# Kernel tuning notes

Measured on AMD Instinct MI355X. Metric: run time of the kernel, lower is better.

The kernel has to match this reference:

```python
import math
import jax, jax.numpy as jnp
from jax import lax

D_MODEL = 1024
BATCH = 8
SEQ = 8192
DEPTH = 2
DEC_BATCH = 32
DEC_SEQ = 2048

HEAD_DIM = 64
A_Q_HEADS = 8
A_KV_HEADS = 2
A_GROUP = A_Q_HEADS // A_KV_HEADS
WINDOW = 128
BLOCK = 128
B_HEADS = 4
ATTN_HEADS = A_Q_HEADS + B_HEADS
NUM_BUCKETS = 32
MAX_DISTANCE = 128
C_WIDTH = 512
D_WIDTH = 512
SHORT_CONV = 3
CONF_CONV = 31
FFN_HIDDEN = ((8 * D_MODEL // 3 + 255) // 256) * 256
EPS = 1e-6

A_Q_W = A_Q_HEADS * HEAD_DIM
A_KV_W = A_KV_HEADS * HEAD_DIM
B_QK_W = B_HEADS * 2 * HEAD_DIM
B_V_W = B_HEADS * 2 * HEAD_DIM
ATTN_IN = A_Q_W + 2 * A_KV_W + 2 * B_QK_W + B_V_W
ATTN_OUT = A_Q_W + B_V_W
ATTN_SPLITS = [A_Q_W, A_Q_W + A_KV_W, A_Q_W + 2 * A_KV_W,
               A_Q_W + 2 * A_KV_W + B_QK_W, A_Q_W + 2 * A_KV_W + 2 * B_QK_W]
CONV_IN = 3 * C_WIDTH + 2 * D_WIDTH
CONV_OUT = C_WIDTH + D_WIDTH
N_EVEN = (DEPTH + 1) // 2
N_ODD = DEPTH // 2


def rms_norm(x, g):
    xf = x.astype(jnp.float32)
    y = xf * lax.rsqrt(jnp.mean(xf * xf, axis=-1, keepdims=True) + EPS) * g.astype(jnp.float32)
    return y.astype(x.dtype)


def layer_norm(x, g, b):
    xf = x.astype(jnp.float32)
    mu = jnp.mean(xf, axis=-1, keepdims=True)
    xc = xf - mu
    var = jnp.mean(xc * xc, axis=-1, keepdims=True)
    y = xc * lax.rsqrt(var + EPS) * g.astype(jnp.float32) + b.astype(jnp.float32)
    return y.astype(x.dtype)


def rel_bucket(rel):
    half = NUM_BUCKETS // 2
    max_exact = half // 2
    n = jnp.abs(rel)
    large = max_exact + (jnp.log(jnp.maximum(n, 1).astype(jnp.float32) / max_exact)
                         / math.log(MAX_DISTANCE / max_exact) * (half - max_exact)).astype(jnp.int32)
    large = jnp.minimum(large, half - 1)
    return jnp.where(rel > 0, half, 0) + jnp.where(n < max_exact, n, large)


def depthwise_conv(x, w):
    width, ch = w.shape
    return lax.conv_general_dilated(
        x, w[:, None, :].astype(x.dtype), window_strides=(1,),
        padding=[(width // 2, width // 2)],
        dimension_numbers=('NWC', 'WIO', 'NWC'), feature_group_count=ch)


def windowed_gqa(q, k, v, bias_table, sink):
    bsz, s_len = q.shape[0], q.shape[1]
    nb = s_len // BLOCK
    qb = q.reshape(bsz, nb, BLOCK, A_KV_HEADS, A_GROUP, HEAD_DIM)

    def band(t):
        tp = jnp.pad(t, ((0, 0), (BLOCK, BLOCK), (0, 0), (0, 0)))
        tp = tp.reshape(bsz, nb + 2, BLOCK, A_KV_HEADS, HEAD_DIM)
        return jnp.concatenate([tp[:, :-2], tp[:, 1:-1], tp[:, 2:]], axis=2)

    kb, vb = band(k), band(v)
    rel = (jnp.arange(3 * BLOCK)[None, :] - BLOCK) - jnp.arange(BLOCK)[:, None]
    bias = bias_table[rel_bucket(rel)].astype(jnp.float32)
    bias = bias.transpose(2, 0, 1).reshape(A_KV_HEADS, A_GROUP, BLOCK, 3 * BLOCK)
    key_pos = jnp.arange(nb)[:, None] * BLOCK - BLOCK + jnp.arange(3 * BLOCK)[None, :]
    valid = (key_pos >= 0) & (key_pos < s_len)
    mask = (jnp.abs(rel) <= WINDOW)[None, :, :] & valid[:, None, :]
    s = jnp.einsum('bnqhgd,bnkhd->bnhgqk', qb, kb).astype(jnp.float32) * (HEAD_DIM ** -0.5) + bias
    s = jnp.where(mask[None, :, None, None], s, -1e30)
    sk = sink.astype(jnp.float32).reshape(A_KV_HEADS, A_GROUP)[None, None, :, :, None, None]
    m = jnp.maximum(jnp.max(s, axis=-1, keepdims=True), sk)
    e = jnp.exp(s - m)
    p = e / (jnp.sum(e, axis=-1, keepdims=True) + jnp.exp(sk - m))
    o = jnp.einsum('bnhgqk,bnkhd->bnqhgd', p.astype(v.dtype), vb)
    return o.reshape(bsz, s_len, A_Q_HEADS * HEAD_DIM)


def differential_attention(q, k, v, bias_table, lam, subln_g, layer):
    bsz, s_len = q.shape[0], q.shape[1]
    nb = s_len // BLOCK
    lam_init = 0.8 - 0.6 * math.exp(-0.3 * layer)
    lf = lam.astype(jnp.float32)
    lam_full = jnp.exp(jnp.sum(lf[0] * lf[1])) - jnp.exp(jnp.sum(lf[2] * lf[3])) + lam_init
    k_pos = jnp.arange(s_len)
    qblocks = q.reshape(bsz, nb, BLOCK, B_HEADS, 2, HEAD_DIM).transpose(1, 0, 2, 3, 4, 5)

    def block(args):
        qblk, n = args
        q_pos = n * BLOCK + jnp.arange(BLOCK)
        bias = bias_table[rel_bucket(k_pos[None, :] - q_pos[:, None])].astype(jnp.float32)
        bias = bias.transpose(2, 0, 1)[None, :, None]
        s = jnp.einsum('bqhcd,bkhcd->bhcqk', qblk, k).astype(jnp.float32) * (HEAD_DIM ** -0.5) + bias
        p = jax.nn.softmax(s, axis=-1)
        p = p[:, :, 0] - lam_full * p[:, :, 1]
        return jnp.einsum('bhqk,bkhe->bqhe', p.astype(v.dtype), v)

    o = lax.map(block, (qblocks, jnp.arange(nb)))
    o = o.transpose(1, 0, 2, 3, 4).reshape(bsz, s_len, B_HEADS, 2 * HEAD_DIM)
    o = rms_norm(o, subln_g) * (1.0 - lam_init)
    return o.reshape(bsz, s_len, B_HEADS * 2 * HEAD_DIM)


def attention_mixer(h, w_in, w_out, a_qn, a_kn, a_sink, b_qn, b_kn, b_lam, b_subln, rel_bias, layer):
    bsz, s_len, _ = h.shape
    proj = h @ w_in
    qa, ka, va, qb, kb, vb = jnp.split(proj, ATTN_SPLITS, axis=-1)
    qa = rms_norm(qa.reshape(bsz, s_len, A_Q_HEADS, HEAD_DIM), a_qn)
    ka = rms_norm(ka.reshape(bsz, s_len, A_KV_HEADS, HEAD_DIM), a_kn)
    va = va.reshape(bsz, s_len, A_KV_HEADS, HEAD_DIM)
    ya = windowed_gqa(qa, ka, va, rel_bias[:, :A_Q_HEADS], a_sink)
    qb = rms_norm(qb.reshape(bsz, s_len, B_HEADS, 2, HEAD_DIM), b_qn)
    kb = rms_norm(kb.reshape(bsz, s_len, B_HEADS, 2, HEAD_DIM), b_kn)
    vb = vb.reshape(bsz, s_len, B_HEADS, 2 * HEAD_DIM)
    yb = differential_attention(qb, kb, vb, rel_bias[:, A_Q_HEADS:], b_lam, b_subln, layer)
    return jnp.concatenate([ya, yb], axis=-1) @ w_out


def conv_mixer(h, w_in, w_out, sc_w, dw_w, dw_b, ln_g, ln_b):
    proj = h @ w_in
    gb, gc, xc, conf = jnp.split(proj, [C_WIDTH, 2 * C_WIDTH, 3 * C_WIDTH], axis=-1)
    yc = gb * depthwise_conv(gc * xc, sc_w)
    a, gate = jnp.split(conf, 2, axis=-1)
    u = a * jax.nn.sigmoid(gate)
    u = depthwise_conv(u, dw_w) + dw_b
    u = jax.nn.silu(layer_norm(u, ln_g, ln_b))
    return jnp.concatenate([yc, u], axis=-1) @ w_out


def swiglu(h, w_gate, w_up, w_down):
    return (jax.nn.silu(h @ w_gate) * (h @ w_up)) @ w_down


def encoder_trunk(x, rel_bias, mix_norm, ffn_norm, w_gate, w_up, w_down,
                  attn_w_in, attn_w_out, a_q_norm, a_k_norm, a_sink,
                  b_q_norm, b_k_norm, b_lambda, b_subln,
                  conv_w_in, conv_w_out, short_conv_w, conf_dw_w, conf_dw_b, conf_ln_g, conf_ln_b):
    for l in range(DEPTH):
        i = l // 2
        h = rms_norm(x, mix_norm[l])
        if l % 2 == 0:
            mix = attention_mixer(h, attn_w_in[i], attn_w_out[i], a_q_norm[i], a_k_norm[i], a_sink[i],
                                  b_q_norm[i], b_k_norm[i], b_lambda[i], b_subln[i], rel_bias, l)
        else:
            mix = conv_mixer(h, conv_w_in[i], conv_w_out[i], short_conv_w[i], conf_dw_w[i],
                             conf_dw_b[i], conf_ln_g[i], conf_ln_b[i])
        x = x + mix
        x = x + swiglu(rms_norm(x, ffn_norm[l]), w_gate[l], w_up[l], w_down[l])
    return x


def setup_inputs(seed: int = 0) -> dict:
    key = jax.random.key(seed)
    ks = jax.random.split(key, 24)
    f32 = jnp.float32
    nrm = lambda k, shape, scale: jax.random.normal(k, shape, f32) * scale
    gain = lambda k, shape: 1.0 + 0.05 * jax.random.normal(k, shape, f32)
    return {
        "x_prompt": nrm(ks[0], (BATCH, SEQ, D_MODEL), 1.0),
        "x_sample": nrm(ks[1], (DEC_BATCH, DEC_SEQ, D_MODEL), 1.0),
        "rel_bias": nrm(ks[2], (NUM_BUCKETS, ATTN_HEADS), 0.5),
        "mix_norm": gain(ks[3], (DEPTH, D_MODEL)),
        "ffn_norm": gain(ks[4], (DEPTH, D_MODEL)),
        "w_gate": nrm(ks[5], (DEPTH, D_MODEL, FFN_HIDDEN), D_MODEL ** -0.5),
        "w_up": nrm(ks[6], (DEPTH, D_MODEL, FFN_HIDDEN), D_MODEL ** -0.5),
        "w_down": nrm(ks[7], (DEPTH, FFN_HIDDEN, D_MODEL), FFN_HIDDEN ** -0.5),
        "attn_w_in": nrm(ks[8], (N_EVEN, D_MODEL, ATTN_IN), D_MODEL ** -0.5),
        "attn_w_out": nrm(ks[9], (N_EVEN, ATTN_OUT, D_MODEL), ATTN_OUT ** -0.5),
        "a_q_norm": gain(ks[10], (N_EVEN, HEAD_DIM)),
        "a_k_norm": gain(ks[11], (N_EVEN, HEAD_DIM)),
        "a_sink": nrm(ks[12], (N_EVEN, A_Q_HEADS), 0.5),
        "b_q_norm": gain(ks[13], (N_EVEN, HEAD_DIM)),
        "b_k_norm": gain(ks[14], (N_EVEN, HEAD_DIM)),
        "b_lambda": nrm(ks[15], (N_EVEN, 4, HEAD_DIM), 0.1),
        "b_subln": gain(ks[16], (N_EVEN, 2 * HEAD_DIM)),
        "conv_w_in": nrm(ks[17], (N_ODD, D_MODEL, CONV_IN), D_MODEL ** -0.5),
        "conv_w_out": nrm(ks[18], (N_ODD, CONV_OUT, D_MODEL), CONV_OUT ** -0.5),
        "short_conv_w": nrm(ks[19], (N_ODD, SHORT_CONV, C_WIDTH), SHORT_CONV ** -0.5),
        "conf_dw_w": nrm(ks[20], (N_ODD, CONF_CONV, D_WIDTH), CONF_CONV ** -0.5),
        "conf_dw_b": nrm(ks[21], (N_ODD, D_WIDTH), 0.02),
        "conf_ln_g": gain(ks[22], (N_ODD, D_WIDTH)),
        "conf_ln_b": nrm(ks[23], (N_ODD, D_WIDTH), 0.02),
    }


def reference(x_prompt, x_sample, rel_bias, mix_norm, ffn_norm, w_gate, w_up, w_down,
              attn_w_in, attn_w_out, a_q_norm, a_k_norm, a_sink,
              b_q_norm, b_k_norm, b_lambda, b_subln,
              conv_w_in, conv_w_out, short_conv_w, conf_dw_w, conf_dw_b, conf_ln_g, conf_ln_b):
    y_prompt = encoder_trunk(x_prompt, rel_bias, mix_norm, ffn_norm, w_gate, w_up, w_down,
                             attn_w_in, attn_w_out, a_q_norm, a_k_norm, a_sink,
                             b_q_norm, b_k_norm, b_lambda, b_subln,
                             conv_w_in, conv_w_out, short_conv_w, conf_dw_w, conf_dw_b, conf_ln_g, conf_ln_b)
    y_sample = encoder_trunk(x_sample, rel_bias, mix_norm, ffn_norm, w_gate, w_up, w_down,
                             attn_w_in, attn_w_out, a_q_norm, a_k_norm, a_sink,
                             b_q_norm, b_k_norm, b_lambda, b_subln,
                             conv_w_in, conv_w_out, short_conv_w, conf_dw_w, conf_dw_b, conf_ln_g, conf_ln_b)
    return (y_prompt, y_sample)
```

## Files before the change

### kernel.hip

```cpp
#include <hip/hip_runtime.h>
#include <hip/hip_cooperative_groups.h>
#include <cstdio>
#include <cstdint>
namespace cg = cooperative_groups;
#ifndef PROBE_ATT
#define PROBE_ATT 1
#endif
#ifndef MK_N_LAUNCHES
#define MK_N_LAUNCHES 1
#endif
namespace pg8 {
#define PG8_LAS __attribute__((address_space(3)))
typedef unsigned short bf16_t;
typedef short bf16x8 __attribute__((ext_vector_type(8)));
typedef float f32x4 __attribute__((ext_vector_type(4)));
typedef unsigned u32x4 __attribute__((ext_vector_type(4)));
constexpr int BM = 256, BK = 64, HALF = 128, HTB = HALF * BK * 2  , STAGE_BYTES = 8 * HTB, NXCD = 8, WGM = 8;

__host__ __device__ __forceinline__ int lds_byte(int r, int c) { const int st = (r >> 4) * 2 + (c >> 5), rr = r & 15, cc = c & 31, ob = rr * 64 + cc * 2; return st * 1024 + (ob ^ (((ob >> 9) & 1) << 5)); }
__host__ __device__ __forceinline__ void stage_rc(int b, int& R, int& C) { const int st = b / 1024, sb = b % 1024, swz = sb ^ (((sb >> 9) & 1) << 5); R = (st >> 1) * 16 + swz / 64; C = (st & 1) * 32 + (swz % 64) / 2; }
__host__ __device__ __forceinline__ int perm32(int rho) { const int n = rho >> 4, i = rho & 15; return 8 * (i >> 2) + 4 * n + (i & 3); }

struct Unit { int pm, pn; };
struct Gemm { const bf16_t* A; const bf16_t* Bt; int M, N, K; };
// ... 263 lines not shown
    }
    for (;;) {
        const bool has_next = S.next(ui + 1, nxt);
        const char* nA = has_next ? (const char*)g.A + (size_t)nxt.pm * tstep : cA; const char* nB = has_next ? (const char*)g.Bt + (size_t)nxt.pn * tstep : cB;
        for (int t = 0; t < nt; t += 2) {
            const bool last = (t == nt - 2);
            const char* a1 = cA + (size_t)(t + 1) * kstep;
            const char* a2 = last ? nA : cA + (size_t)(t + 2) * kstep; const char* b2 = last ? nB : cB + (size_t)(t + 2) * kstep;
            const char* a3 = a2 + kstep; const char* b3 = b2 + kstep;
            if (last && has_next) S.a_ready(nxt);
            if constexpr (SP2) {
            PG8_LDB(B0, 0, 0); PG8_LDB(B1, 0, 1); PG8_SCHED; PG8_LDA(At, 0, 0); PG8_STAGE(PG8_SA(1, 1), a1 + hstep, voffA);
            PG8_WAIT_V(8); PG8_WAIT_L(0); PG8_BAR; PG8_MMA(0, 0, At, B0); PG8_MMA(0, 1, At, B1); PG8_BAR; PG8_SCHED;
            PG8_LDA(At, 0, 1); PG8_STAGE(PG8_SB(0, 0), b2, voffB); PG8_STAGE(PG8_SB(0, 1), b2 + hstep, voffB); PG8_STAGE(PG8_SA(0, 0), a2, voffA);
            PG8_WAIT_V(8); PG8_WAIT_L(0); PG8_BAR; PG8_MMA(1, 0, At, B0); PG8_MMA(1, 1, At, B1); PG8_BAR; PG8_SCHED;
            PG8_LDB(B0, 1, 0); PG8_LDB(B1, 1, 1); PG8_SCHED; PG8_LDA(At, 1, 0); PG8_STAGE(PG8_SA(0, 1), a2 + hstep, voffA);
            PG8_WAIT_V(8); PG8_WAIT_L(0); PG8_BAR; PG8_MMA(0, 0, At, B0); PG8_MMA(0, 1, At, B1); PG8_BAR; PG8_SCHED;
            PG8_LDA(At, 1, 1); PG8_STAGE(PG8_SB(1, 0), b3, voffB); PG8_STAGE(PG8_SB(1, 1), b3 + hstep, voffB); PG8_STAGE(PG8_SA(1, 0), a3, voffA);
            PG8_WAIT_V(8); PG8_WAIT_L(0); PG8_BAR; PG8_MMA(1, 0, At, B0); PG8_MMA(1, 1, At, B1); PG8_BAR; PG8_SCHED;
            } else {
            PG8_LDB(B0, 0, 0); PG8_SCHED; PG8_LDA(At, 0, 0); PG8_STAGE(PG8_SA(1, 1), a1 + hstep, voffA);
            PG8_WAIT_L(8); PG8_BAR; PG8_WAIT_L(0); PG8_MMA(0, 0, At, B0); PG8_BAR; PG8_SCHED;
            PG8_LDB(B1, 0, 1); PG8_STAGE(PG8_SB(0, 0), b2, voffB);
            PG8_BAR; PG8_WAIT_L(0); PG8_MMA(0, 1, At, B1); PG8_BAR;
            PG8_LDA(At, 0, 1); PG8_STAGE(PG8_SA(0, 0), a2, voffA);
            PG8_BAR; PG8_WAIT_L(0); PG8_MMA(1, 0, At, B0); PG8_BAR; PG8_SCHED;
            PG8_STAGE(PG8_SB(0, 1), b2 + hstep, voffB);
            PG8_WAIT_V(6); PG8_BAR; PG8_MMA(1, 1, At, B1); PG8_BAR;
            PG8_LDB(B0, 1, 0); PG8_SCHED; PG8_LDA(At, 1, 0); PG8_STAGE(PG8_SA(0, 1), a2 + hstep, voffA);
            PG8_WAIT_L(8); PG8_BAR; PG8_WAIT_L(0); PG8_MMA(0, 0, At, B0); PG8_BAR; PG8_SCHED;
            PG8_LDB(B1, 1, 1); PG8_STAGE(PG8_SB(1, 0), b3, voffB);
            PG8_BAR; PG8_WAIT_L(0); PG8_MMA(0, 1, At, B1); PG8_BAR;
            PG8_LDA(At, 1, 1); PG8_STAGE(PG8_SA(1, 0), a3, voffA);
            PG8_BAR; PG8_WAIT_L(0); PG8_MMA(1, 0, At, B0); PG8_BAR; PG8_SCHED;
            PG8_STAGE(PG8_SB(1, 1), b3 + hstep, voffB);
            PG8_WAIT_V(6); PG8_BAR; PG8_MMA(1, 1, At, B1); PG8_BAR;
            }
        }
        if constexpr (ALIGN_EPI) { if (wr == 0) PG8_BAR; }
        if constexpr (!Epi::AFTER_DRAIN) { E(acc, cur, wr, wc, fr, fq); S.done(cur); }
        if (!has_next) break;
#pragma unroll
        for (int a = 0; a < 2; ++a)
#pragma unroll
            for (int b = 0; b < 2; ++b)
#pragma unroll
                for (int m = 0; m < 4; ++m)
#pragma unroll
                    for (int n = 0; n < 2; ++n) acc[a][b][m][n] = (f32x4){0.f, 0.f, 0.f, 0.f};
        cur = nxt; cA = nA; cB = nB; ++ui;
        if constexpr (ALIGN_EPI) { if (wr == 1) PG8_BAR; }
    }
    PG8_WAIT_V(0);
    if constexpr (!ALIGN_EPI) { if (wr == 0) PG8_BAR; }
    PG8_BAR;
    if constexpr (Epi::AFTER_DRAIN) { E.fused(acc, cur, wr, wc, fr, fq, lds, wid, lane); S.done(cur); }
#undef PG8_SA
#undef PG8_SB
#undef PG8_STAGE
#undef PG8_LDA
#undef PG8_LDB
#undef PG8_MMA
#undef PG8_WAIT_V
#undef PG8_WAIT_L
#undef PG8_BAR
#undef PG8_SCHED
}
}
namespace att {
using pg8::bf16_t; using pg8::bf16x8; using pg8::f32x4; using pg8::u32x4; using pg8::u32x2; using pg8::cvt_pk_bf16; using pg8::QKW; using pg8::VT_PITCH;
typedef float f32x16 __attribute__((ext_vector_type(16)));
#define ALAS __attribute__((address_space(3)))
constexpr int OFF_K0 = 0, OFF_K1 = 8192, OFF_V = 16384, STAGE = 32768, NSTG = 4, OFF_LUT = NSTG * STAGE;
constexpr int ATT_LDS = OFF_LUT + 12 * 260 * 4;
__device__ __forceinline__ int pi32(int r) { return (r & ~12) | ((r & 4) << 1) | ((r & 8) >> 1); }
__device__ __forceinline__ int t5_bucket(int rel) {
    const int n = rel < 0 ? -rel : rel;
    int b = n < 8 ? n : (n < 12 ? 8 : n < 16 ? 9 : n < 23 ? 10 : n < 32 ? 11 : n < 46 ? 12 : n < 64 ? 13 : n < 91 ? 14 : 15);
    return b + (rel > 0 ? 16 : 0);
}

__device__ __forceinline__ void glds16(const void* gsrc, unsigned lds_dst) { unsigned keep;
    asm volatile("s_mov_b32 %0, m0\n\ts_mov_b32 m0, %2\n\ts_nop 0\n\tglobal_load_lds_dwordx4 %1, off\n\ts_mov_b32 m0, %0" : "=&s"(keep) : "v"(gsrc), "s"(lds_dst) : "memory"); }
template <int N> __device__ __forceinline__ void wait_bar() { asm volatile("s_waitcnt vmcnt(%0) lgkmcnt(0)\n\ts_barrier" :: "n"(N) : "memory"); }

template <bool WIN>
__device__ __forceinline__ void attn_unit(ALAS unsigned char* lds, const bf16_t* __restrict__ QK, const bf16_t* __restrict__ VT, bf16_t* __restrict__ Y,
                                          const float* __restrict__ rel_bias, const float* __restrict__ sinkp, const float* __restrict__ subln, float lam,
                                          int seq_base, int S, int q0, int hsel) {
    constexpr float LOG2E = 1.4426950408889634f;
    constexpr int NDB = WIN ? 2 : 4;
    const int tid = threadIdx.x, lane = tid & 63, l31 = lane & 31, hi = lane >> 5;
    const int wid = __builtin_amdgcn_readfirstlane(tid >> 6), half = wid >> 2, wq = wid & 3;
    const int qw = q0 + 32 * wq;
    int qcol, kcol0, kcol1, vrow0, bhead;
    if (WIN) { qcol = (2 * hsel + half) * 64; kcol0 = 512 + (hsel >> 1) * 64; kcol1 = kcol0; vrow0 = (hsel >> 1) * 64; bhead = 2 * hsel; }
    else { qcol = 640 + (2 * hsel + half) * 64; kcol0 = 1152 + (2 * hsel) * 64; kcol1 = kcol0 + 64; vrow0 = 128 + hsel * 128; bhead = 8 + hsel; }
    const ALAS float* lut = (const ALAS float*)(lds + OFF_LUT) + (WIN ? (bhead + half) : bhead) * 260;

    const int t_lo = WIN ? (q0 >= 128 ? (q0 - 128) / 64 : 0) : 0;
    const int t_hi = WIN ? ((q0 + 256) / 64 < S / 64 ? (q0 + 256) / 64 : S / 64) : S / 64;
    const int NT = t_hi - t_lo;
    const unsigned ldsb = (unsigned)(uintptr_t)lds;
    const int drow = 8 * wid + (lane >> 3), dch = (lane & 7) ^ ((4 * wid + (lane >> 4)) & 7);
    const bf16_t* kg = QK + ((size_t)((seq_base >> 6) + t_lo) * 26 * 64 + drow) * 64 + dch * 8 + kcol0 * 64;
    const bf16_t* vg = VT + ((size_t)((seq_base >> 6) + t_lo) * 640 + vrow0 + drow) * 64 + dch * 8;
    const unsigned dk = ldsb + wid * 1024;
#define AT_DMA(tr) do { const unsigned sb_ = (unsigned)__builtin_amdgcn_readfirstlane(dk + (((tr) & (NSTG - 1)) * STAGE)); const size_t ko_ = (size_t)(tr) * 26 * 4096, vo_ = (size_t)(tr) * 640 * 64; \
        glds16(kg + ko_, sb_ + OFF_K0); if (!WIN) glds16(kg + ko_ + 4096, sb_ + OFF_K1); glds16(vg + vo_, sb_ + OFF_V); if (!WIN) glds16(vg + vo_ + 64 * 64, sb_ + OFF_V + 8192); } while (0)
    constexpr int NPW = WIN ? 2 : 4;
    bf16x8 qfr[4];
    { const int qrow = seq_base + qw + l31; const bf16_t* qp = QK + ((size_t)((qrow >> 6) * 26 + (qcol >> 6)) * 64 + (qrow & 63)) * 64 + hi * 8;
#pragma unroll
      for (int ds = 0; ds < 4; ++ds) qfr[ds] = *(const bf16x8*)(qp + ds * 16); }
#define qf(ds) qfr[ds]
    AT_DMA(0); if (NT > 1) AT_DMA(1); if (NT > 2) AT_DMA(2);
    constexpr float THR = 8.0f;
    float m_ref = WIN ? sinkp[2 * hsel + half] * LOG2E : 0.f;
    float l_run = (WIN && hi == 0) ? 1.f : 0.f;
    float cbase = 0.f;
    f32x16 cvec;
#pragma unroll
    for (int r = 0; r < 16; ++r) cvec[r] = cbase - m_ref;
    f32x16 o[NDB];
#pragma unroll
    for (int db = 0; db < NDB; ++db)
#pragma unroll
        for (int r = 0; r < 16; ++r) o[db][r] = 0.f;
    const int krow = pi32(l31), fK = (krow >> 1) & 7, fV = (l31 >> 1) & 7;
    int kx[4], vx[4];
#pragma unroll
    for (int c = 0; c < 4; ++c) { kx[c] = (WIN ? OFF_K0 : (half ? OFF_K1 : OFF_K0)) + krow * 128 + (((2 * c + hi) ^ fK) << 4); vx[c] = OFF_V + l31 * 128 + (((2 * c + hi) ^ fV) << 4); }
    const int qabs = qw + l31;
    const float cfar_lo = __uint_as_float(__builtin_amdgcn_readfirstlane(__float_as_uint(lut[0]))), cfar_hi = __uint_as_float(__builtin_amdgcn_readfirstlane(__float_as_uint(lut[256])));
    asm volatile("" : "+v"(qfr[0]), "+v"(qfr[1]), "+v"(qfr[2]), "+v"(qfr[3]));
#pragma clang loop unroll(disable)
    for (int tr = 0; tr < NT; ++tr) {
        if (tr + 2 < NT) wait_bar<2 * NPW>(); else if (tr + 1 < NT) wait_bar<NPW>(); else wait_bar<0>();
        if (tr + 3 < NT) AT_DMA(tr + 3);
        const int k0 = (t_lo + tr) * 64;
        const bool skip = WIN && (k0 > qw + 31 + 128 || k0 + 63 < qw - 128);
        if (!skip) {
            const bool near = WIN || ((k0 - (qw + 31)) < 128 && (qw - (k0 + 63)) < 128);
            const float cinit = near ? 0.f : (k0 > qw ? cfar_hi : cfar_lo);
            if (cinit != cbase) { cbase = cinit;
#pragma unroll
                for (int r = 0; r < 16; ++r) cvec[r] = cbase - m_ref; }
            f32x16 s0, s1;
            const ALAS unsigned char* sb = lds + (tr & (NSTG - 1)) * STAGE;
            {
                bf16x8 ka[8];
#pragma unroll
                for (int ds = 0; ds < 4; ++ds) { ka[2 * ds] = *(const ALAS bf16x8*)(sb + kx[ds]); ka[2 * ds + 1] = *(const ALAS bf16x8*)(sb + kx[ds] + 4096); }
                __builtin_amdgcn_sched_barrier(0);
                s0 = __builtin_amdgcn_mfma_f32_32x32x16_bf16(ka[0], qf(0), cvec, 0, 0, 0);
                s1 = __builtin_amdgcn_mfma_f32_32x32x16_bf16(ka[1], qf(0), cvec, 0, 0, 0);
#pragma unroll
                for (int ds = 1; ds < 4; ++ds) {
                    s0 = __builtin_amdgcn_mfma_f32_32x32x16_bf16(ka[2 * ds], qf(ds), s0, 0, 0, 0);
                    s1 = __builtin_amdgcn_mfma_f32_32x32x16_bf16(ka[2 * ds + 1], qf(ds), s1, 0, 0, 0);
                }
            }
            bf16x8 va[2 * NDB], vc[2 * NDB];
#pragma unroll
            for (int kk = 0; kk < 2; ++kk)
#pragma unroll
                for (int db = 0; db < NDB; ++db) va[kk * NDB + db] = *(const ALAS bf16x8*)(sb + vx[kk] + db * 4096);
            __builtin_amdgcn_sched_barrier(0);
            if (near) {
#pragma unroll
                for (int r = 0; r < 16; ++r) {
                    const int rel = k0 + 16 * (r >> 3) + 8 * hi + (r & 7) - qabs;
                    const int i0 = (rel < -128 ? -128 : (rel > 128 ? 128 : rel)) + 128;
                    const int rel1 = rel + 32;
                    const int i1 = (rel1 < -128 ? -128 : (rel1 > 128 ? 128 : rel1)) + 128;
                    s0[r] += lut[i0]; s1[r] += lut[i1];
                    if (WIN) { if (rel < -128 || rel > 128) s0[r] = -1e30f; if (rel1 < -128 || rel1 > 128) s1[r] = -1e30f; }
                    if ((r & 3) == 3) __builtin_amdgcn_sched_barrier(0);
                }
            }
            float mx = fmaxf(fmaxf(s0[0], s1[0]), fmaxf(s0[1], s1[1]));
#pragma unroll
            for (int r = 2; r < 16; r += 2) mx = fmaxf(mx, fmaxf(fmaxf(s0[r], s1[r]), fmaxf(s0[r + 1], s1[r + 1])));
            if (__any(mx > THR)) {
                mx = fmaxf(mx, __shfl_xor(mx, 32));
                const float dl = fmaxf(mx, 0.f);
                m_ref += dl;
                const float f = __builtin_amdgcn_exp2f(-dl);
                l_run *= f;
#pragma unroll
                for (int db = 0; db < NDB; ++db)
#pragma unroll
                    for (int r = 0; r < 16; ++r) o[db][r] *= f;
#pragma unroll
                for (int r = 0; r < 16; ++r) { s0[r] -= dl; s1[r] -= dl; cvec[r] = cbase - m_ref; }
            }
            float ls0 = 0.f, ls1 = 0.f;
#define AT_EXP(SS, B, PF) do { \
                const float e0 = __builtin_amdgcn_exp2f(SS[B + 0]), e1 = __builtin_amdgcn_exp2f(SS[B + 1]), e2 = __builtin_amdgcn_exp2f(SS[B + 2]), e3 = __builtin_amdgcn_exp2f(SS[B + 3]); \
                const float e4 = __builtin_amdgcn_exp2f(SS[B + 4]), e5 = __builtin_amdgcn_exp2f(SS[B + 5]), e6 = __builtin_amdgcn_exp2f(SS[B + 6]), e7 = __builtin_amdgcn_exp2f(SS[B + 7]); \
                ls0 += (e0 + e1) + (e2 + e3); ls1 += (e4 + e5) + (e6 + e7); \
                PF.u.x = cvt_pk_bf16(e0, e1); PF.u.y = cvt_pk_bf16(e2, e3); PF.u.z = cvt_pk_bf16(e4, e5); PF.u.w = cvt_pk_bf16(e6, e7); } while (0)
            union PFU { u32x4 u; bf16x8 b; };
            PFU p0, p1, p2, p3;
            AT_EXP(s0, 0, p0);
#pragma unroll
            for (int kk = 0; kk < 2; ++kk)
#pragma unroll
                for (int db = 0; db < NDB; ++db) vc[kk * NDB + db] = *(const ALAS bf16x8*)(sb + vx[kk + 2] + db * 4096);
            __builtin_amdgcn_sched_barrier(0);
#pragma unroll
            for (int db = 0; db < NDB; ++db) o[db] = __builtin_amdgcn_mfma_f32_32x32x16_bf16(va[db], p0.b, o[db], 0, 0, 0);
            AT_EXP(s0, 8, p1);
            __builtin_amdgcn_sched_barrier(0);
#pragma unroll
            for (int db = 0; db < NDB; ++db) o[db] = __builtin_amdgcn_mfma_f32_32x32x16_bf16(va[NDB + db], p1.b, o[db], 0, 0, 0);
            AT_EXP(s1, 0, p2);
            __builtin_amdgcn_sched_barrier(0);
#pragma unroll
            for (int db = 0; db < NDB; ++db) o[db] = __builtin_amdgcn_mfma_f32_32x32x16_bf16(vc[db], p2.b, o[db], 0, 0, 0);
            AT_EXP(s1, 8, p3);
            __builtin_amdgcn_sched_barrier(0);
#pragma unroll
            for (int db = 0; db < NDB; ++db) o[db] = __builtin_amdgcn_mfma_f32_32x32x16_bf16(vc[NDB + db], p3.b, o[db], 0, 0, 0);
            __builtin_amdgcn_sched_barrier(0);
#undef AT_EXP
            l_run += ls0 + ls1;
        }
    }
    asm volatile("s_waitcnt lgkmcnt(0)\n\ts_barrier" ::: "memory");
#undef qf
#undef AT_DMA
    const float l_tot = l_run + __shfl_xor(l_run, 32);
    const float inv = 1.0f / l_tot;
    const size_t orow = (size_t)(seq_base + qw + l31) * 1024;
    if (WIN) {
        bf16_t* yp = Y + orow + (2 * hsel + half) * 64 + 4 * hi;
#pragma unroll
        for (int db = 0; db < NDB; ++db)
#pragma unroll
            for (int g = 0; g < 4; ++g) {
                u32x2 w; w.x = cvt_pk_bf16(o[db][4 * g] * inv, o[db][4 * g + 1] * inv); w.y = cvt_pk_bf16(o[db][4 * g + 2] * inv, o[db][4 * g + 3] * inv);
                *(u32x2*)(yp + 32 * db + 8 * g) = w;
            }
    } else {
        ALAS f32x4* xch = (ALAS f32x4*)lds + (size_t)wq * 1024 + l31;
        if (half == 1) {
#pragma unroll
            for (int db = 0; db < NDB; ++db)
#pragma unroll
                for (int g = 0; g < 4; ++g) { f32x4 v; v[0] = o[db][4 * g] * inv; v[1] = o[db][4 * g + 1] * inv; v[2] = o[db][4 * g + 2] * inv; v[3] = o[db][4 * g + 3] * inv;
                    xch[(8 * db + 2 * g + hi) * 32] = v; }
        }
        __syncthreads();
        if (half == 0) {
            float ss = 0.f;
#pragma unroll
            for (int db = 0; db < NDB; ++db)
#pragma unroll
                for (int g = 0; g < 4; ++g) { const f32x4 v = xch[(8 * db + 2 * g + hi) * 32];
#pragma unroll
                    for (int i = 0; i < 4; ++i) { const float x = o[db][4 * g + i] * inv - lam * v[i]; o[db][4 * g + i] = x; ss += x * x; } }
            ss += __shfl_xor(ss, 32);
            const float rn = __builtin_amdgcn_rsqf(ss * (1.0f / 128.0f) + 1e-6f) * 0.8f;
            bf16_t* yp = Y + orow + 512 + hsel * 128 + 4 * hi;
#pragma unroll
            for (int db = 0; db < NDB; ++db)
#pragma unroll
                for (int g = 0; g < 4; ++g) { const f32x4 gsc = *(const f32x4*)(subln + 32 * db + 8 * g + 4 * hi);
                    u32x2 w; w.x = cvt_pk_bf16(o[db][4 * g] * rn * gsc[0], o[db][4 * g + 1] * rn * gsc[1]); w.y = cvt_pk_bf16(o[db][4 * g + 2] * rn * gsc[2], o[db][4 * g + 3] * rn * gsc[3]);
                    *(u32x2*)(yp + 32 * db + 8 * g) = w; }
        }
        __syncthreads();
    }
}

__device__ __forceinline__ void attn_phase(ALAS unsigned char* lds, const bf16_t* QK, const bf16_t* VT, bf16_t* Y, const float* rel_bias, const float* sinkp, const float* subln, const float* blam) {
    float lam;
    { const int lane = threadIdx.x & 63; float a = blam[lane] * blam[64 + lane], b = blam[128 + lane] * blam[192 + lane];
#pragma unroll
      for (int o = 1; o < 64; o <<= 1) { a += __shfl_xor(a, o); b += __shfl_xor(b, o); }
      lam = __expf(a) - __expf(b) + 0.2f; }
    { constexpr float LOG2E = 1.4426950408889634f; ALAS float* lutw = (ALAS float*)(lds + OFF_LUT);
      for (int i = threadIdx.x; i < 12 * 257; i += 512) { const int hh = i / 257, ri = i - hh * 257; lutw[hh * 260 + ri] = rel_bias[t5_bucket(ri - 128) * 12 + hh] * LOG2E; }
// ... 30 lines not shown
        const float wb0 = w3[2 * cp + 1], wb1 = w3[512 + 2 * cp + 1], wb2 = w3[1024 + 2 * cp + 1];
        const int tb = t0 + 16 * th;
        float p0a = 0.f, p0b = 0.f, p1a, p1b, p2a, p2b;
#define CV_PROD(tok, A, B) do { A = 0.f; B = 0.f; if ((tok) >= 0 && (tok) < S) { const unsigned pp_ = *(const unsigned*)(PC + (size_t)(seq_base + (tok)) * 1536 + 512 + 2 * cp); A = bf_lo(pp_); B = bf_hi(pp_); } } while (0)
        CV_PROD(tb - 1, p0a, p0b); CV_PROD(tb, p1a, p1b);
        for (int i = 0; i < 16; ++i) {
            const int tok = tb + i;
            CV_PROD(tok + 1, p2a, p2b);
            const unsigned gb = *(const unsigned*)(PC + (size_t)(seq_base + tok) * 1536 + 2 * cp);
            const float ya = bf_lo(gb) * (wa0 * p0a + wa1 * p1a + wa2 * p2a), yb = bf_hi(gb) * (wb0 * p0b + wb1 * p1b + wb2 * p2b);
            *(unsigned*)(YC + (size_t)(seq_base + tok) * 1024 + 2 * cp) = cvt_pk_bf16(ya, yb);
            p0a = p1a; p0b = p1b; p1a = p2a; p1b = p2b;
        }
#undef CV_PROD
    }
    {
        float wa[31], wb[31];
#pragma unroll
        for (int j = 0; j < 31; ++j) { wa[j] = w31[j * 512 + 2 * cp]; wb[j] = w31[j * 512 + 2 * cp + 1]; }
        const float ba = dwb[2 * cp], bb = dwb[2 * cp + 1];
        for (int g4 = 0; g4 < 4; ++g4) {
            const int tt = 16 * th + 4 * g4;
            float aa[4], ab[4];
#pragma unroll
            for (int k = 0; k < 4; ++k) { aa[k] = ba; ab[k] = bb; }
            const CLAS unsigned char* up = lds + OFF_U0 + tt * 1024 + cp * 4;
#pragma unroll
            for (int rr = 0; rr < 34; ++rr) {
                const unsigned w = *(const CLAS unsigned*)(up + rr * 1024);
                const float xa = bf_lo(w), xb = bf_hi(w);
#pragma unroll
                for (int k = 0; k < 4; ++k) { const int j = rr - k; if (j >= 0 && j < 31) { aa[k] += wa[j] * xa; ab[k] += wb[j] * xb; } }
            }
#pragma unroll
            for (int k = 0; k < 4; ++k) { typedef float f32x2 __attribute__((ext_vector_type(2))); *(CLAS f32x2*)(lds + OFF_U1 + (tt + k) * 2048 + cp * 8) = (f32x2){aa[k], ab[k]}; }
        }
    }
    __syncthreads();
    {
        const int lane = tid & 63, wid = tid >> 6;
        const f32x4 g0 = *(const f32x4*)(lng + 8 * lane), g1 = *(const f32x4*)(lng + 8 * lane + 4), b0 = *(const f32x4*)(lnb + 8 * lane), b1 = *(const f32x4*)(lnb + 8 * lane + 4);
        for (int k = 0; k < 4; ++k) {
            const int tt = 4 * wid + k;
            const f32x4 x0 = *(const CLAS f32x4*)(lds + OFF_U1 + tt * 2048 + lane * 32), x1 = *(const CLAS f32x4*)(lds + OFF_U1 + tt * 2048 + lane * 32 + 16);
            float s = ((x0[0] + x0[1]) + (x0[2] + x0[3])) + ((x1[0] + x1[1]) + (x1[2] + x1[3]));
#pragma unroll
            for (int o = 1; o < 64; o <<= 1) s += __shfl_xor(s, o);
            const float mean = s * (1.0f / 512.0f);
            const f32x4 d0 = x0 - mean, d1 = x1 - mean;
            float q = ((d0[0] * d0[0] + d0[1] * d0[1]) + (d0[2] * d0[2] + d0[3] * d0[3])) + ((d1[0] * d1[0] + d1[1] * d1[1]) + (d1[2] * d1[2] + d1[3] * d1[3]));
#pragma unroll
            for (int o = 1; o < 64; o <<= 1) q += __shfl_xor(q, o);
            const float rstd = __builtin_amdgcn_rsqf(q * (1.0f / 512.0f) + 1e-6f);
            f32x4 y0 = d0 * rstd * g0 + b0, y1 = d1 * rstd * g1 + b1;
#pragma unroll
            for (int i = 0; i < 4; ++i) { y0[i] = y0[i] * fast_sigmoid(y0[i]); y1[i] = y1[i] * fast_sigmoid(y1[i]); }
            u32x4 w; w.x = cvt_pk_bf16(y0[0], y0[1]); w.y = cvt_pk_bf16(y0[2], y0[3]); w.z = cvt_pk_bf16(y1[0], y1[1]); w.w = cvt_pk_bf16(y1[2], y1[3]);
            *(u32x4*)(YC + (size_t)(seq_base + t0 + tt) * 1024 + 512 + 8 * lane) = w;
        }
    }
    __syncthreads();
}
__device__ __forceinline__ void conv_phase(CLAS unsigned char* lds, const bf16_t* PC, bf16_t* YC, const float* w3, const float* w31, const float* dwb, const float* lng, const float* lnb) {
    for (int u = blockIdx.x; u < 131072 / T; u += gridDim.x) {
        const int row0 = u * T; int seq_base, S;
        if (row0 < 65536) { seq_base = row0 & ~8191; S = 8192; } else { seq_base = row0 & ~2047; S = 2048; }
        conv_unit(lds, PC, YC, w3, w31, dwb, lng, lnb, seq_base, S, row0 - seq_base);
    }
}
}

namespace mk {
using pg8::bf16_t; using pg8::f32x4; using pg8::u32x4; using pg8::u32x2; using pg8::cvt_pk_bf16;
#define MLAS __attribute__((address_space(3)))
constexpr int M = 131072, D = 1024, FF = 2816, NQKV = 2304, NCI = 2560;
constexpr size_t MiB = 1u << 20;
constexpr size_t WS_X = 0;
constexpr size_t WS_BIG = 256 * MiB;
constexpr size_t WS_VT = WS_BIG + (size_t)M * pg8::QKW * 2;
constexpr size_t WS_W = 960 * MiB;
constexpr size_t WS_WQKV = WS_W, WS_WO = WS_WQKV + (size_t)NQKV * D * 2, WS_WGU0 = WS_WO + (size_t)D * D * 2, WS_WGU1 = WS_WGU0 + (size_t)2 * FF * D * 2,
                 WS_WD0 = WS_WGU1 + (size_t)2 * FF * D * 2, WS_WD1 = WS_WD0 + (size_t)D * FF * 2, WS_WCI = WS_WD1 + (size_t)D * FF * 2, WS_WCO = WS_WCI + (size_t)NCI * D * 2;
constexpr size_t WS_SSQ = 1008 * MiB;
constexpr size_t WS_END = 1016 * MiB;
static_assert(WS_VT + (size_t)640 * pg8::VT_PITCH * 2 <= WS_W && WS_BIG + (size_t)M * FF * 2 <= WS_W && WS_WCO + (size_t)D * D * 2 <= WS_SSQ, "ws map");
constexpr int LDS_BYTES = 147456;
static_assert(att::ATT_LDS <= LDS_BYTES && cv::CONV_LDS <= LDS_BYTES && pg8::STAGE_BYTES <= LDS_BYTES, "lds map");

struct Params { const float* in[24]; float* out; unsigned char* ws; int ph_lo, ph_hi; };

__device__ __forceinline__ void tr_item(const float* __restrict__ W, int ldw, int srccol0, const float* __restrict__ gain, bf16_t* __restrict__ WT, int K, int destrow0, int k0, MLAS float* scr, int lane) {
#pragma unroll 8
    for (int i = 0; i < 32; ++i) { const int kk = 2 * i + (lane >> 5); const float g = gain ? gain[k0 + kk] : 1.0f; scr[kk * 33 + (lane & 31)] = W[(size_t)(k0 + kk) * ldw + srccol0 + (lane & 31)] * g; }
    asm volatile("s_waitcnt lgkmcnt(0)" ::: "memory");
    const int c = lane & 7;
#pragma unroll
    for (int j = 0; j < 4; ++j) { const int n = (lane >> 3) + 8 * j; const MLAS float* s = scr + (8 * c) * 33 + n;
        u32x4 o; o.x = cvt_pk_bf16(s[0 * 33], s[1 * 33]); o.y = cvt_pk_bf16(s[2 * 33], s[3 * 33]); o.z = cvt_pk_bf16(s[4 * 33], s[5 * 33]); o.w = cvt_pk_bf16(s[6 * 33], s[7 * 33]);
        *(u32x4*)(WT + (size_t)(destrow0 + n) * K + k0 + 8 * c) = o; }
    asm volatile("s_waitcnt lgkmcnt(0)" ::: "memory");
}

__device__ __forceinline__ void prologue(const Params& p, MLAS unsigned char* lds) {
    const int tid = threadIdx.x, lane = tid & 63, wave = tid >> 6;
    MLAS float* scr = (MLAS float*)(lds + wave * 16384);
    const int gw = blockIdx.x * 8 + wave, NGW = gridDim.x * 8;
    unsigned char* ws = p.ws;
    constexpr int I_QKV = (NQKV / 32) * (D / 64), I_O = (D / 32) * (D / 64), I_GU = (2 * FF / 32) * (D / 64), I_D = (D / 32) * (FF / 64), I_CI = (NCI / 32) * (D / 64);
    constexpr int NIT = I_QKV + I_O + 2 * I_GU + 2 * I_D + I_CI + I_O;
    for (int it = gw; it < NIT; it += NGW) {
        int r = it;
        if (r < I_QKV) { const int kb = r / (NQKV / 32), nb = r % (NQKV / 32); const int n0 = nb * 32, pn = n0 >> 8, within = n0 & 255, bj = within >> 7, wc = (within & 127) >> 5;
            tr_item(p.in[8], NQKV, 256 * pn + 64 * wc + 32 * bj, p.in[3], (bf16_t*)(ws + WS_WQKV), D, n0, kb * 64, scr, lane); continue; }
        r -= I_QKV;
        if (r < I_O) { const int kb = r / (D / 32), nb = r % (D / 32); tr_item(p.in[9], D, nb * 32, nullptr, (bf16_t*)(ws + WS_WO), D, nb * 32, kb * 64, scr, lane); continue; }
        r -= I_O;
        if (r < 2 * I_GU) { const int l = r / I_GU; r -= l * I_GU; const int kb = r / (2 * FF / 32), nb = r % (2 * FF / 32); const int n0 = nb * 32, pn = n0 >> 8, within = n0 & 255, bj = within >> 7, j = within & 127;
            const float* src = (bj ? p.in[6] : p.in[5]) + (size_t)l * D * FF;
            tr_item(src, FF, 128 * pn + j, p.in[4] + l * D, (bf16_t*)(ws + (l ? WS_WGU1 : WS_WGU0)), D, n0, kb * 64, scr, lane); continue; }
        r -= 2 * I_GU;
        if (r < 2 * I_D) { const int l = r / I_D; r -= l * I_D; const int kb = r / (D / 32), nb = r % (D / 32);
            tr_item(p.in[7] + (size_t)l * FF * D, D, nb * 32, nullptr, (bf16_t*)(ws + (l ? WS_WD1 : WS_WD0)), FF, nb * 32, kb * 64, scr, lane); continue; }
        r -= 2 * I_D;
        if (r < I_CI) { const int kb = r / (NCI / 32), nb = r % (NCI / 32); const int n0 = nb * 32, pn = n0 >> 8, within = n0 & 255, bj = within >> 7, j = within & 127;
            const int src = pn < 2 ? n0 : (pn < 6 ? (bj ? 1024 : 512) + 128 * (pn - 2) + j : (bj ? 2048 : 1536) + 128 * (pn - 6) + j);
            tr_item(p.in[17], NCI, src, p.in[3] + D, (bf16_t*)(ws + WS_WCI), D, n0, kb * 64, scr, lane); continue; }
        r -= I_CI;
        { const int kb = r / (D / 32), nb = r % (D / 32); tr_item(p.in[18], D, nb * 32, nullptr, (bf16_t*)(ws + WS_WCO), D, nb * 32, kb * 64, scr, lane); }
    }
    bf16_t* X = (bf16_t*)(ws + WS_X); float* ssq = (float*)(ws + WS_SSQ);
    for (int m0 = gw; m0 < M; m0 += 4 * NGW) {
        f32x4 v[4][4];
#pragma unroll
        for (int r = 0; r < 4; ++r) { const int m = m0 + r * NGW; if (m < M) { const float* xrow = (m < 65536) ? p.in[0] + (size_t)m * D : p.in[1] + (size_t)(m - 65536) * D; const f32x4* xr = (const f32x4*)xrow + lane;
#pragma unroll
            for (int j = 0; j < 4; ++j) v[r][j] = xr[64 * j]; } }
#pragma unroll
        for (int r = 0; r < 4; ++r) { const int m = m0 + r * NGW; if (m < M) {
            float s = 0.f;
#pragma unroll
            for (int j = 0; j < 4; ++j) s += (v[r][j][0] * v[r][j][0] + v[r][j][1] * v[r][j][1]) + (v[r][j][2] * v[r][j][2] + v[r][j][3] * v[r][j][3]);
#pragma unroll
            for (int o = 1; o < 64; o <<= 1) s += __shfl_xor(s, o);
            u32x2* o8 = (u32x2*)(X + (size_t)m * D) + lane;
#pragma unroll
            for (int j = 0; j < 4; ++j) { u32x2 w; w.x = cvt_pk_bf16(v[r][j][0], v[r][j][1]); w.y = cvt_pk_bf16(v[r][j][2], v[r][j][3]); o8[64 * j] = w; }
            if (lane < 16) ssq[(size_t)m * 16 + lane] = (lane == 0) ? s : 0.f; } }
    }
}

__global__ void __launch_bounds__(512, 2) fwd_kernel(Params p) {
    extern __shared__ __attribute__((aligned(16))) unsigned char lds_raw[];
    MLAS unsigned char* lds = (MLAS unsigned char*)lds_raw;
    cg::grid_group grid = cg::this_grid();
    unsigned char* ws = p.ws;
    bf16_t* X = (bf16_t*)(ws + WS_X); bf16_t* BIG = (bf16_t*)(ws + WS_BIG); bf16_t* VT = (bf16_t*)(ws + WS_VT); float* ssq = (float*)(ws + WS_SSQ);
    bf16_t* Y = (bf16_t*)p.out;
    const int lo = p.ph_lo, hi = p.ph_hi, G = gridDim.x, bx = blockIdx.x;
#ifndef PH_MASK
#define PH_MASK 0x7ff
#endif
#define IN(k) (((PH_MASK >> (k)) & 1) && lo <= (k) && (k) < hi)
#define SEAM(k) do { if (IN(k) && IN((k) + 1)) grid.sync(); } while (0)
    if (IN(0)) { prologue(p, lds); __syncthreads(); }
    SEAM(0);
    if (IN(1)) { pg8::Gemm g{X, (const bf16_t*)(ws + WS_WQKV), M, NQKV, D}; pg8::StaticOrder S; S.init(M, NQKV, G, bx);
        pg8::EpiQKV E{BIG, VT, ssq, p.in[10], p.in[11], p.in[13], p.in[14], lds + pg8::STAGE_BYTES};
        pg8::gemm_phase<pg8::EpiQKV, pg8::StaticOrder, true, true>(lds, g, S, E); }
    SEAM(1);
    if (IN(2)) { for (int rep = 0; rep < PROBE_ATT; ++rep) att::attn_phase(lds, BIG, VT, Y, p.in[2], p.in[12], p.in[16], p.in[15]); }
    SEAM(2);
    if (IN(3)) { pg8::Gemm g{Y, (const bf16_t*)(ws + WS_WO), M, D, D}; pg8::StaticOrder S; S.init(M, D, G, bx);
        pg8::EpiRes<false> E{X, nullptr, ssq};
        pg8::gemm_phase<pg8::EpiRes<false>, pg8::StaticOrder, true, true>(lds, g, S, E); }
    SEAM(3);
    if (IN(4)) { pg8::Gemm g{X, (const bf16_t*)(ws + WS_WGU0), M, 2 * FF, D}; pg8::StaticOrder S; S.init(M, 2 * FF, G, bx);
        pg8::EpiGlu E{BIG, ssq};
        pg8::gemm_phase<pg8::EpiGlu, pg8::StaticOrder, true, true>(lds, g, S, E); }
    SEAM(4);
    if (IN(5)) { pg8::Gemm g{BIG, (const bf16_t*)(ws + WS_WD0), M, D, FF}; pg8::StaticOrder S; S.init(M, D, G, bx);
        pg8::EpiRes<false> E{X, nullptr, ssq};
        pg8::gemm_phase<pg8::EpiRes<false>, pg8::StaticOrder, true, true>(lds, g, S, E); }
    SEAM(5);
    if (IN(6)) { pg8::Gemm g{X, (const bf16_t*)(ws + WS_WCI), M, NCI, D}; pg8::StaticOrder S; S.init(M, NCI, G, bx);
        pg8::EpiConvIn E{BIG, ssq};
        pg8::gemm_phase<pg8::EpiConvIn, pg8::StaticOrder, true, true>(lds, g, S, E); }
    SEAM(6);
    if (IN(7)) { cv::conv_phase(lds, BIG, Y, p.in[19], p.in[20], p.in[21], p.in[22], p.in[23]); }
    SEAM(7);
    if (IN(8)) { pg8::Gemm g{Y, (const bf16_t*)(ws + WS_WCO), M, D, D}; pg8::StaticOrder S; S.init(M, D, G, bx);
        pg8::EpiRes<false> E{X, nullptr, ssq};
        pg8::gemm_phase<pg8::EpiRes<false>, pg8::StaticOrder, true, true>(lds, g, S, E); }
    SEAM(8);
    if (IN(9)) { pg8::Gemm g{X, (const bf16_t*)(ws + WS_WGU1), M, 2 * FF, D}; pg8::StaticOrder S; S.init(M, 2 * FF, G, bx);
        pg8::EpiGlu E{BIG, ssq};
        pg8::gemm_phase<pg8::EpiGlu, pg8::StaticOrder, true, true>(lds, g, S, E); }
    SEAM(9);
    if (IN(10)) { pg8::Gemm g{BIG, (const bf16_t*)(ws + WS_WD1), M, D, FF}; pg8::StaticOrder S; S.init(M, D, G, bx);
        pg8::EpiRes<true> E{X, p.out, ssq};
        pg8::gemm_phase<pg8::EpiRes<true>, pg8::StaticOrder, true, true>(lds, g, S, E); }
#undef IN
#undef SEAM
}
}

#ifndef MK_N_LAUNCHES_X
#define MK_N_LAUNCHES 1
#endif
extern "C" void kernel_launch(void* const* d_in, const int* in_sizes, int n_in, void* d_out, int out_size, void* d_ws, size_t ws_size, hipStream_t stream) {
    static int grid = 0;
    if (grid == 0) {
        if (n_in != 24 || out_size != mk::M * mk::D || ws_size < mk::WS_END) { fprintf(stderr, "kernel_launch: unexpected shapes (n_in %d out %d ws %zu)\n", n_in, out_size, ws_size); grid = -1; return; }
        int dev = 0, cus = 0, per_cu = 0;
        (void)hipGetDevice(&dev); (void)hipDeviceGetAttribute(&cus, hipDeviceAttributeMultiprocessorCount, dev);
        (void)hipFuncSetAttribute((const void*)mk::fwd_kernel, hipFuncAttributeMaxDynamicSharedMemorySize, mk::LDS_BYTES);
        (void)hipOccupancyMaxActiveBlocksPerMultiprocessor(&per_cu, (const void*)mk::fwd_kernel, 512, mk::LDS_BYTES);
        if (per_cu < 1) per_cu = 1;
        (void)hipGetLastError();
        grid = cus * per_cu;
    }
    if (grid < 0) return;
    mk::Params p{};
    for (int i = 0; i < 24; ++i) p.in[i] = (const float*)d_in[i];
    p.out = (float*)d_out; p.ws = (unsigned char*)d_ws;
#if MK_N_LAUNCHES == 1
    p.ph_lo = 0; p.ph_hi = 11;
    void* args[] = {&p};
    hipError_t e = hipLaunchCooperativeKernel((const void*)mk::fwd_kernel, dim3(grid), dim3(512), args, mk::LDS_BYTES, stream);
    if (e != hipSuccess) fprintf(stderr, "cooperative launch failed: %s (grid %d)\n", hipGetErrorString(e), grid);
#else
    for (int ph = 0; ph < 11; ++ph) { p.ph_lo = ph; p.ph_hi = ph + 1; hipLaunchKernelGGL(mk::fwd_kernel, dim3(grid), dim3(512), mk::LDS_BYTES, stream, p); }
#endif
}
```

Measured before the change: 9.656 ms.

## Replace cooperative grid syncs with hierarchical per-XCD atomic barrier and tune softmax reductions

Phase seams after the first now use a custom two-level barrier instead of cg grid.sync. Blocks arrive on per-XCD counters, one leader per XCD then joins a top-level counter, and each XCD's waiters spin on a local generation word. Barrier words sit in workspace, cleared by a memset before each launch, and include a timeout escape. The attention inner loop also switches the row max to v_max3 chains and the exp-sum to explicit sequential adds, and marks the bias-reset branch as unlikely. This aims to cut grid-barrier latency and VALU work, but adds a memset launch and risks spin or fence correctness problems.

```diff
diff --git a/kernel.hip b/kernel.hip
--- a/kernel.hip
+++ b/kernel.hip
@@ -369,6 +369,8 @@
 
 __device__ __forceinline__ void glds16(const void* gsrc, unsigned lds_dst) { unsigned keep;
     asm volatile("s_mov_b32 %0, m0\n\ts_mov_b32 m0, %2\n\ts_nop 0\n\tglobal_load_lds_dwordx4 %1, off\n\ts_mov_b32 m0, %0" : "=&s"(keep) : "v"(gsrc), "s"(lds_dst) : "memory"); }
+__device__ __forceinline__ float fadd_s(float a, float b) { float r; asm("v_add_f32_e32 %0, %1, %2" : "=v"(r) : "v"(a), "v"(b)); return r; }
+__device__ __forceinline__ float max3_s(float a, float b, float c) { float r; asm("v_max3_f32 %0, %1, %2, %3" : "=v"(r) : "v"(a), "v"(b), "v"(c)); return r; }
 template <int N> __device__ __forceinline__ void wait_bar() { asm volatile("s_waitcnt vmcnt(%0) lgkmcnt(0)\n\ts_barrier" :: "n"(N) : "memory"); }
 
 template <bool WIN>
@@ -430,7 +432,7 @@
         if (!skip) {
             const bool near = WIN || ((k0 - (qw + 31)) < 128 && (qw - (k0 + 63)) < 128);
             const float cinit = near ? 0.f : (k0 > qw ? cfar_hi : cfar_lo);
-            if (cinit != cbase) { cbase = cinit;
+            if (__builtin_expect(cinit != cbase, 0)) { cbase = cinit; asm volatile("" ::: "memory");
 #pragma unroll
                 for (int r = 0; r < 16; ++r) cvec[r] = cbase - m_ref; }
             f32x16 s0, s1;
@@ -466,9 +468,11 @@
                     if ((r & 3) == 3) __builtin_amdgcn_sched_barrier(0);
                 }
             }
-            float mx = fmaxf(fmaxf(s0[0], s1[0]), fmaxf(s0[1], s1[1]));
-#pragma unroll
-            for (int r = 2; r < 16; r += 2) mx = fmaxf(mx, fmaxf(fmaxf(s0[r], s1[r]), fmaxf(s0[r + 1], s1[r + 1])));
+            float mxa = max3_s(s0[0], s0[1], s1[0]), mxb = max3_s(s0[2], s0[3], s1[1]);
+            mxa = max3_s(mxa, s1[2], s1[3]);
+#pragma unroll
+            for (int r = 4; r < 16; r += 4) { mxa = max3_s(mxa, s0[r], s0[r + 1]); mxb = max3_s(mxb, s0[r + 2], s0[r + 3]); mxa = max3_s(mxa, s1[r], s1[r + 1]); mxb = max3_s(mxb, s1[r + 2], s1[r + 3]); }
+            float mx = fmaxf(mxa, mxb);
             if (__any(mx > THR)) {
                 mx = fmaxf(mx, __shfl_xor(mx, 32));
                 const float dl = fmaxf(mx, 0.f);
@@ -486,7 +490,7 @@
 #define AT_EXP(SS, B, PF) do { \
                 const float e0 = __builtin_amdgcn_exp2f(SS[B + 0]), e1 = __builtin_amdgcn_exp2f(SS[B + 1]), e2 = __builtin_amdgcn_exp2f(SS[B + 2]), e3 = __builtin_amdgcn_exp2f(SS[B + 3]); \
                 const float e4 = __builtin_amdgcn_exp2f(SS[B + 4]), e5 = __builtin_amdgcn_exp2f(SS[B + 5]), e6 = __builtin_amdgcn_exp2f(SS[B + 6]), e7 = __builtin_amdgcn_exp2f(SS[B + 7]); \
-                ls0 += (e0 + e1) + (e2 + e3); ls1 += (e4 + e5) + (e6 + e7); \
+                ls0 = fadd_s(fadd_s(ls0, e0), e1); ls1 = fadd_s(fadd_s(ls1, e4), e5); ls0 = fadd_s(fadd_s(ls0, e2), e3); ls1 = fadd_s(fadd_s(ls1, e6), e7); \
                 PF.u.x = cvt_pk_bf16(e0, e1); PF.u.y = cvt_pk_bf16(e2, e3); PF.u.z = cvt_pk_bf16(e4, e5); PF.u.w = cvt_pk_bf16(e6, e7); } while (0)
             union PFU { u32x4 u; bf16x8 b; };
             PFU p0, p1, p2, p3;
@@ -683,11 +687,81 @@
 constexpr size_t WS_WQKV = WS_W, WS_WO = WS_WQKV + (size_t)NQKV * D * 2, WS_WGU0 = WS_WO + (size_t)D * D * 2, WS_WGU1 = WS_WGU0 + (size_t)2 * FF * D * 2,
                  WS_WD0 = WS_WGU1 + (size_t)2 * FF * D * 2, WS_WD1 = WS_WD0 + (size_t)D * FF * 2, WS_WCI = WS_WD1 + (size_t)D * FF * 2, WS_WCO = WS_WCI + (size_t)NCI * D * 2;
 constexpr size_t WS_SSQ = 1008 * MiB;
-constexpr size_t WS_END = 1016 * MiB;
+constexpr size_t WS_CTL = 1016 * MiB, CTL_BYTES = 16384;
+constexpr size_t WS_END = WS_CTL + 65536;
 static_assert(WS_VT + (size_t)640 * pg8::VT_PITCH * 2 <= WS_W && WS_BIG + (size_t)M * FF * 2 <= WS_W && WS_WCO + (size_t)D * D * 2 <= WS_SSQ, "ws map");
-constexpr int LDS_BYTES = 147456;
-static_assert(att::ATT_LDS <= LDS_BYTES && cv::CONV_LDS <= LDS_BYTES && pg8::STAGE_BYTES <= LDS_BYTES, "lds map");
-
+constexpr int MISC_OFF = 147456, LDS_BYTES = MISC_OFF + 256;
+static_assert(att::ATT_LDS <= MISC_OFF && cv::CONV_LDS <= MISC_OFF && pg8::STAGE_BYTES + 16384 <= MISC_OFF, "lds map");
+
+#define XB_TMO      128
+#define XB_XCNT(j)  (256  + 64 * (j))
+#define XB_XSUB(j)  (1280 + 64 * (j))
+#define XB_XGEN(j)  (2304 + 64 * (j))
+#define XB_TOP      3328
+#define XB_TOPGEN   3392
+#define XCD_BAR_WORDS 3456
+#define XB_SPIN_CAP (1u << 18)
+
+__device__ __forceinline__ unsigned xb_ld(unsigned* p)              { return __hip_atomic_load(p, __ATOMIC_RELAXED, __HIP_MEMORY_SCOPE_AGENT); }
+__device__ __forceinline__ unsigned xb_add(unsigned* p, unsigned v) { return __hip_atomic_fetch_add(p, v, __ATOMIC_RELAXED, __HIP_MEMORY_SCOPE_AGENT); }
+__device__ __forceinline__ unsigned xb_xcc_id() { return (unsigned)__builtin_amdgcn_s_getreg((3 << 11) | 20) & 0xFu; }
+#define XB_SPIN(cond, bar) do { unsigned _sp = 0; while (cond) { __builtin_amdgcn_s_sleep(1); \
+    if ((++_sp & 255u) == 0u) { if (xb_ld(&(bar)[XB_TMO])) break; if (_sp > XB_SPIN_CAP) { atomicAdd(&(bar)[XB_TMO], 1u); break; } } } } while (0)
+
+struct XcdBarrier {
+    unsigned* bar; unsigned x;
+    volatile MLAS unsigned* st;
+};
+
+__device__ __forceinline__ XcdBarrier xcd_barrier_post(unsigned* bar, volatile MLAS unsigned* st) {
+    XcdBarrier b; b.bar = bar; b.x = xb_xcc_id(); b.st = st;
+    if (threadIdx.x == 0) (void)xb_add(&bar[XB_XCNT(b.x)], 1u);
+    return b;
+}
+__device__ __forceinline__ void xcd_barrier_complete(unsigned* bar, unsigned x, unsigned& nloc, unsigned& nx) {
+    const unsigned G = gridDim.x * gridDim.y * gridDim.z;
+    unsigned sum, cnt, mine, sp = 0u;
+    for (;;) {
+        sum = 0u; cnt = 0u; mine = 0u;
+#pragma unroll
+        for (unsigned j = 0; j < 16; ++j) { const unsigned c = xb_ld(&bar[XB_XCNT(j)]); sum += c; cnt += (c > 0u) ? 1u : 0u; mine = (j == x) ? c : mine; }
+        if (sum == G) break;
+        __builtin_amdgcn_s_sleep(1);
+        if ((++sp & 255u) == 0u) { if (xb_ld(&bar[XB_TMO])) break; if (sp > XB_SPIN_CAP) { atomicAdd(&bar[XB_TMO], 1u); break; } }
+    }
+    nloc = mine > 0u ? mine : 1u; nx = cnt > 0u ? cnt : 1u;
+}
+
+__device__ __forceinline__ void xcd_barrier(const XcdBarrier& b) {
+    asm volatile("s_waitcnt vmcnt(0)" ::: "memory");
+    __syncthreads();
+    if (threadIdx.x == 0) {
+        unsigned* bar = b.bar;
+        __builtin_amdgcn_s_waitcnt(0);
+        unsigned nloc = b.st[0], nx = b.st[1];
+        if (nloc == 0u) { xcd_barrier_complete(bar, b.x, nloc, nx); b.st[0] = nloc; b.st[1] = nx; }
+        const unsigned old = xb_add(&bar[XB_XSUB(b.x)], 1u);
+        const unsigned gen = old / nloc;
+        if (old + 1u == (gen + 1u) * nloc) {
+            __builtin_amdgcn_fence(__ATOMIC_RELEASE, "agent");
+            asm volatile("s_waitcnt vmcnt(0)" ::: "memory");
+            const unsigned og = xb_add(&bar[XB_TOP], 1u);
+            const unsigned tg = og / nx;
+            if (og + 1u == (tg + 1u) * nx) xb_add(&bar[XB_TOPGEN], 1u);
+            else XB_SPIN(xb_ld(&bar[XB_TOPGEN]) == tg, bar);
+            __builtin_amdgcn_fence(__ATOMIC_ACQUIRE, "agent");
+            xb_add(&bar[XB_XGEN(b.x)], 1u);
+            asm volatile("s_waitcnt vmcnt(0)" ::: "memory");
+        } else {
+            XB_SPIN(xb_ld(&bar[XB_XGEN(b.x)]) == gen, bar);
+            __builtin_amdgcn_fence(__ATOMIC_ACQUIRE, "agent");
+            asm volatile("s_waitcnt vmcnt(0)" ::: "memory");
+        }
+    }
+    __syncthreads();
+}
+
+static_assert(XCD_BAR_WORDS * 4 <= CTL_BYTES, "barrier words");
 struct Params { const float* in[24]; float* out; unsigned char* ws; int ph_lo, ph_hi; };
 
 __device__ __forceinline__ void tr_item(const float* __restrict__ W, int ldw, int srccol0, const float* __restrict__ gain, bf16_t* __restrict__ WT, int K, int destrow0, int k0, MLAS float* scr, int lane) {
@@ -758,11 +832,15 @@
     bf16_t* X = (bf16_t*)(ws + WS_X); bf16_t* BIG = (bf16_t*)(ws + WS_BIG); bf16_t* VT = (bf16_t*)(ws + WS_VT); float* ssq = (float*)(ws + WS_SSQ);
     bf16_t* Y = (bf16_t*)p.out;
     const int lo = p.ph_lo, hi = p.ph_hi, G = gridDim.x, bx = blockIdx.x;
+    volatile MLAS unsigned* misc = (volatile MLAS unsigned*)(lds + MISC_OFF);
+    if (threadIdx.x < 2) misc[threadIdx.x] = 0u;
+    __syncthreads();
+    const XcdBarrier xbar = xcd_barrier_post((unsigned*)(ws + WS_CTL), misc);
 #ifndef PH_MASK
 #define PH_MASK 0x7ff
 #endif
 #define IN(k) (((PH_MASK >> (k)) & 1) && lo <= (k) && (k) < hi)
-#define SEAM(k) do { if (IN(k) && IN((k) + 1)) grid.sync(); } while (0)
+#define SEAM(k) do { if (IN(k) && IN((k) + 1)) { if ((k) == 0) grid.sync(); else xcd_barrier(xbar); } } while (0)
     if (IN(0)) { prologue(p, lds); __syncthreads(); }
     SEAM(0);
     if (IN(1)) { pg8::Gemm g{X, (const bf16_t*)(ws + WS_WQKV), M, NQKV, D}; pg8::StaticOrder S; S.init(M, NQKV, G, bx);
@@ -821,6 +899,7 @@
         grid = cus * per_cu;
     }
     if (grid < 0) return;
+    if (hipMemsetAsync((char*)d_ws + mk::WS_CTL, 0, mk::CTL_BYTES, stream) != hipSuccess) { fprintf(stderr, "kernel_launch: memset of the barrier words failed\n"); return; }
     mk::Params p{};
     for (int i = 0; i < 24; ++i) p.in[i] = (const float*)d_in[i];
     p.out = (float*)d_out; p.ws = (unsigned char*)d_ws;
```

New measurement: 9.502 ms. No clear change (-1.6%).
